# Kernel tuning notes

Measured on AMD Instinct MI355X. Metric: run time of the kernel, lower is better.

## Reference

```python
import math
import jax, jax.numpy as jnp
from jax import lax
import numpy as np

D_MODEL = 1024
BATCH = 4
SEQ = 8192
DEPTH = 2

D_MIX = D_MODEL
HEAD_DIM = 64
M_WIDTH = D_MIX // 2
M_HEAD_DIM = 128
M_HEADS = M_WIDTH // M_HEAD_DIM
M_CHUNK = 64
CONV_W = 4
B_WIDTH = D_MIX // 4
B_HEADS = B_WIDTH // HEAD_DIM
MOBA_BLOCK = 256
MOBA_TOPK = 3
N_WIDTH = D_MIX // 4
N_HEADS = N_WIDTH // HEAD_DIM
CMP_LEN = 32
CMP_STRIDE = 16
CMP_HIDDEN = 128
SEL_BLOCK = 64
SEL_TOPK = 16
WINDOW = 512
Q_BLOCK = 64
D_FF = 4 * D_MODEL
ROPE_THETA = 500000.0
ROT_DIM = HEAD_DIM // 4
NORM_EPS = 1e-6
NEG = -1e30
BIG = 1e9

SPLITS = ((M_WIDTH,) * 4 + (M_HEADS, M_HEADS)
          + (B_WIDTH,) * 3
          + (N_WIDTH,) + (HEAD_DIM,) * 6
          + (3 * N_HEADS,))
D_IN = sum(SPLITS)
SPLIT_POINTS = tuple(int(v) for v in np.cumsum(SPLITS)[:-1])


def rmsnorm(x, g):
    xf = x.astype(jnp.float32)
    y = xf * lax.rsqrt(jnp.mean(xf * xf, axis=-1, keepdims=True) + NORM_EPS)
    return (y * g.astype(jnp.float32)).astype(x.dtype)


def partial_rope(x):
    S = x.shape[-2]
    half = ROT_DIM // 2
    inv_freq = jnp.exp(-math.log(ROPE_THETA) * jnp.arange(half, dtype=jnp.float32) * (2.0 / ROT_DIM))
    ang = jnp.arange(S, dtype=jnp.float32)[:, None] * inv_freq[None, :]
    cos, sin = jnp.cos(ang), jnp.sin(ang)
    x1, x2, rest = x[..., :half], x[..., half:ROT_DIM], x[..., ROT_DIM:]
    return jnp.concatenate([x1 * cos - x2 * sin, x2 * cos + x1 * sin, rest], axis=-1)


def causal_conv(x, w):
    S = x.shape[1]
    xp = jnp.pad(x, ((0, 0), (CONV_W - 1, 0), (0, 0)))
    return sum(xp[:, j:j + S] * w[j] for j in range(CONV_W))


def masked_softmax(s, mask):
    p = jax.nn.softmax(jnp.where(mask, s, NEG), axis=-1)
    return jnp.where(mask, p, 0.0)


def mlstm(q, k, v, o_pre, i_pre, f_pre, norm_g):
    B, S, _ = q.shape
    NC, L, H, D = S // M_CHUNK, M_CHUNK, M_HEADS, M_HEAD_DIM

    def to_chunks(t):
        return t.reshape(B, NC, L, H, D).transpose(1, 0, 3, 2, 4)

    qc, kc, vc = to_chunks(q), to_chunks(k) * (D ** -0.5), to_chunks(v)
    lf = jax.nn.log_sigmoid(f_pre).reshape(B, NC, L, H).transpose(1, 0, 3, 2)
    li = i_pre.reshape(B, NC, L, H).transpose(1, 0, 3, 2)
    causal = jnp.tril(jnp.ones((L, L), dtype=bool))

    def step(carry, xs):
        C, n, m = carry
        qt, kt, vt, lft, lit = xs
        b = jnp.cumsum(lft, axis=-1)
        dmat = jnp.where(causal, b[..., :, None] - b[..., None, :] + lit[..., None, :], -jnp.inf)
        inter = b + m[..., None]
        m_t = jnp.maximum(inter, jnp.max(dmat, axis=-1))
        w_intra = jnp.exp(dmat - m_t[..., None])
        w_prev = jnp.exp(inter - m_t)
        s = jnp.einsum('bhtd,bhsd->bhts', qt, kt) * w_intra
        num = jnp.einsum('bhts,bhse->bhte', s, vt) + w_prev[..., None] * jnp.einsum('bhtd,bhde->bhte', qt, C)
        den = jnp.sum(s, axis=-1) + w_prev * jnp.einsum('bhtd,bhd->bht', qt, n)
        h = num / jnp.maximum(jnp.abs(den), jnp.exp(-m_t))[..., None]
        b_last = b[..., -1]
        g = b_last[..., None] - b + lit
        m_new = jnp.maximum(b_last + m, jnp.max(g, axis=-1))
        a = jnp.exp(b_last + m - m_new)
        w_s = jnp.exp(g - m_new[..., None])
        C = a[..., None, None] * C + jnp.einsum('bhs,bhsd,bhse->bhde', w_s, kt, vt)
        n = a[..., None] * n + jnp.einsum('bhs,bhsd->bhd', w_s, kt)
        return (C, n, m_new), h

    init = (jnp.zeros((B, H, D, D), jnp.float32), jnp.zeros((B, H, D), jnp.float32),
            jnp.zeros((B, H), jnp.float32))
    _, h = lax.scan(step, init, (qc, kc, vc, lf, li))
    h = h.transpose(1, 0, 3, 2, 4).reshape(B, S, H, D)
    h = rmsnorm(h, norm_g.reshape(H, D)).reshape(B, S, M_WIDTH)
    return jax.nn.sigmoid(o_pre) * h


def moba(q, k, v, q_g, k_g):
    B, S, _ = q.shape
    H, D, BS = B_HEADS, HEAD_DIM, MOBA_BLOCK
    heads = lambda t: t.reshape(B, S, H, D).transpose(0, 2, 1, 3)
    q = partial_rope(rmsnorm(heads(q), q_g))
    k = partial_rope(rmsnorm(heads(k), k_g))
    v = heads(v)
    NB = -(-S // BS)
    pad = NB * BS - S
    kp = jnp.pad(k, ((0, 0), (0, 0), (0, pad), (0, 0)))
    vp = jnp.pad(v, ((0, 0), (0, 0), (0, pad), (0, 0)))
    kb = kp.reshape(B, H, NB, BS, D)
    vb = vp.reshape(B, H, NB, BS, D)
    kmean = jnp.mean(kb, axis=3)
    topk = min(MOBA_TOPK, NB)
    scale = D ** -0.5
    gather = jax.vmap(jax.vmap(lambda blocks, idx: blocks[idx]))

    def block(j):
        t0 = j * Q_BLOCK
        tq = t0 + jnp.arange(Q_BLOCK)
        qj = lax.dynamic_slice_in_dim(q, t0, Q_BLOCK, axis=2)
        own = t0 // BS
        gs = jnp.einsum('bhqd,bhnd->bhqn', qj, kmean)
        gs = jnp.where(jnp.arange(NB) < own, gs, NEG)
        _, idx = lax.top_k(gs, topk)
        gk, gv = gather(kb, idx), gather(vb, idx)
        s_sel = jnp.einsum('bhqd,bhqrkd->bhqrk', qj, gk) * scale
        s_sel = jnp.where((jnp.arange(topk) < own)[:, None], s_sel, NEG).reshape(B, H, Q_BLOCK, topk * BS)
        ko = lax.dynamic_slice_in_dim(kp, own * BS, BS, axis=2)
        vo = lax.dynamic_slice_in_dim(vp, own * BS, BS, axis=2)
        s_own = jnp.einsum('bhqd,bhkd->bhqk', qj, ko) * scale
        s_own = jnp.where(own * BS + jnp.arange(BS)[None, :] <= tq[:, None], s_own, NEG)
        p = jax.nn.softmax(jnp.concatenate([s_sel, s_own], axis=-1), axis=-1)
        p_sel = p[..., :topk * BS].reshape(B, H, Q_BLOCK, topk, BS)
        p_own = p[..., topk * BS:]
        return (jnp.einsum('bhqrk,bhqrkd->bhqd', p_sel, gv)
                + jnp.einsum('bhqk,bhkd->bhqd', p_own, vo))

    out = lax.map(block, jnp.arange(S // Q_BLOCK))
    return out.transpose(1, 0, 3, 2, 4).reshape(B, S, B_WIDTH)


def nsa(q, kc, vc, ks, vs, kw, vw, g_pre, q_g, k_g, pe, w1, w2):
    B, S, _ = q.shape
    H, D = N_HEADS, HEAD_DIM
    scale = D ** -0.5
    q = rmsnorm(q.reshape(B, S, H, D), q_g).transpose(0, 2, 1, 3)
    qr = partial_rope(q)
    ks = partial_rope(rmsnorm(ks, k_g[1]))
    kw = partial_rope(rmsnorm(kw, k_g[2]))

    n_sub = CMP_LEN // CMP_STRIDE
    Nc = S // CMP_STRIDE - n_sub + 1

    def compress(t, pe_, w1_, w2_):
        c = t.reshape(B, S // CMP_STRIDE, CMP_STRIDE, D)
        blocks = jnp.concatenate([c[:, r:Nc + r] for r in range(n_sub)], axis=2) + pe_
        hid = jax.nn.silu(blocks.reshape(B, Nc, CMP_LEN * D) @ w1_)
        return hid @ w2_

    Kc = rmsnorm(compress(kc, pe[0], w1[0], w2[0]), k_g[0])
    Vc = compress(vc, pe[1], w1[1], w2[1])
    c_end = jnp.arange(Nc) * CMP_STRIDE + CMP_LEN - 1

    Nsel = S // SEL_BLOCK
    c_start = np.arange(Nc) * CMP_STRIDE
    s_start = np.arange(Nsel) * SEL_BLOCK
    overlap = jnp.asarray(((c_start[:, None] < s_start[None, :] + SEL_BLOCK)
                           & (c_start[:, None] + CMP_LEN > s_start[None, :])).astype(np.float32))
    ksb = ks.reshape(B, Nsel, SEL_BLOCK, D)
    vsb = vs.reshape(B, Nsel, SEL_BLOCK, D)
    ksel = min(SEL_TOPK, Nsel)
    gather_b = jax.vmap(lambda blocks, idx: blocks[idx])
    kw_pad = jnp.pad(kw, ((0, 0), (WINDOW, 0), (0, 0)))
    vw_pad = jnp.pad(vw, ((0, 0), (WINDOW, 0), (0, 0)))
    gates = jax.nn.sigmoid(g_pre).reshape(B, S, 3, H)

    def block(j):
        t0 = j * Q_BLOCK
        tq = t0 + jnp.arange(Q_BLOCK)
        qj = lax.dynamic_slice_in_dim(q, t0, Q_BLOCK, axis=2)
        qrj = lax.dynamic_slice_in_dim(qr, t0, Q_BLOCK, axis=2)
        s_c = jnp.einsum('bhqd,bcd->bhqc', qj, Kc) * scale
        p_c = masked_softmax(s_c, c_end[None, :] <= tq[:, None])
        o_c = jnp.einsum('bhqc,bcd->bhqd', p_c, Vc)
        imp = jnp.einsum('bhqc,cn->bqn', p_c, overlap)
        blk_q = tq // SEL_BLOCK
        jn = jnp.arange(Nsel)
        causal_blk = jn[None, :] <= blk_q[:, None]
        forced = causal_blk & ((jn[None, :] == 0) | (jn[None, :] >= blk_q[:, None] - 1))
        imp = jnp.where(forced, BIG, jnp.where(causal_blk, imp, NEG))
        _, sidx = lax.top_k(imp, ksel)
        gk, gv = gather_b(ksb, sidx), gather_b(vsb, sidx)
        pos = sidx[..., None] * SEL_BLOCK + jnp.arange(SEL_BLOCK)
        mask_s = (pos <= tq[None, :, None, None])[:, None]
        s_s = jnp.where(mask_s, jnp.einsum('bhqd,bqrkd->bhqrk', qrj, gk) * scale, NEG)
        p_s = jax.nn.softmax(s_s.reshape(B, H, Q_BLOCK, ksel * SEL_BLOCK), axis=-1)
        o_s = jnp.einsum('bhqrk,bqrkd->bhqd', p_s.reshape(B, H, Q_BLOCK, ksel, SEL_BLOCK), gv)
        kwj = lax.dynamic_slice_in_dim(kw_pad, t0, WINDOW + Q_BLOCK, axis=1)
        vwj = lax.dynamic_slice_in_dim(vw_pad, t0, WINDOW + Q_BLOCK, axis=1)
        posw = t0 - WINDOW + jnp.arange(WINDOW + Q_BLOCK)
        mask_w = ((posw[None, :] <= tq[:, None]) & (posw[None, :] > tq[:, None] - WINDOW)
                  & (posw[None, :] >= 0))
        s_w = jnp.where(mask_w, jnp.einsum('bhqd,bkd->bhqk', qrj, kwj) * scale, NEG)
        o_w = jnp.einsum('bhqk,bkd->bhqd', jax.nn.softmax(s_w, axis=-1), vwj)
        gj = lax.dynamic_slice_in_dim(gates, t0, Q_BLOCK, axis=1).transpose(0, 2, 3, 1)[..., None]
        return gj[:, 0] * o_c + gj[:, 1] * o_s + gj[:, 2] * o_w

    out = lax.map(block, jnp.arange(S // Q_BLOCK))
    return out.transpose(1, 0, 3, 2, 4).reshape(B, S, N_WIDTH)


def setup_inputs(seed: int = 0) -> dict:
    key = jax.random.key(seed)
    ks = jax.random.split(key, 20)
    nrm = lambda k, shape, s: jax.random.normal(k, shape, jnp.float32) * s
    L = DEPTH
    b_i = nrm(ks[2], (L, M_HEADS), 0.1)
    b_f = jnp.linspace(3.0, 6.0, M_HEADS, dtype=jnp.float32)[None, :] + nrm(ks[3], (L, M_HEADS), 0.1)
    return {
        "x": nrm(ks[0], (BATCH, SEQ, D_MODEL), 1.0),
        "w_in": nrm(ks[1], (L, D_MODEL, D_IN), D_MODEL ** -0.5),
        "b_if": jnp.concatenate([b_i, b_f], axis=-1),
        "conv_qk": nrm(ks[4], (L, CONV_W, 2 * M_WIDTH), CONV_W ** -0.5),
        "m_norm": 1.0 + nrm(ks[5], (L, M_WIDTH), 0.02),
        "moba_qk_norm": 1.0 + nrm(ks[6], (L, 2, HEAD_DIM), 0.02),
        "nsa_q_norm": 1.0 + nrm(ks[7], (L, HEAD_DIM), 0.02),
        "nsa_k_norm": 1.0 + nrm(ks[8], (L, 3, HEAD_DIM), 0.02),
# ... rest of the reference not shown
```

## Files before the change

### kernel.hip

```cpp
#include <hip/hip_runtime.h>
#include <hip/hip_cooperative_groups.h>
#include <cstdio>
#include <cstdint>
namespace cg = cooperative_groups;
namespace pg8 {
#define PG8_LAS __attribute__((address_space(3)))
typedef unsigned short bf16_t;
typedef short bf16x8 __attribute__((ext_vector_type(8)));
typedef float f32x4 __attribute__((ext_vector_type(4)));
typedef unsigned u32x4 __attribute__((ext_vector_type(4)));
constexpr int BM = 256, BK = 64, HALF = 128, HTB = HALF * BK * 2  , STAGE_BYTES = 8 * HTB, NXCD = 8, WGM = 8;

__host__ __device__ __forceinline__ int lds_byte(int r, int c) { const int st = (r >> 4) * 2 + (c >> 5), rr = r & 15, cc = c & 31, ob = rr * 64 + cc * 2; return st * 1024 + (ob ^ (((ob >> 9) & 1) << 5)); }
__host__ __device__ __forceinline__ void stage_rc(int b, int& R, int& C) { const int st = b / 1024, sb = b % 1024, swz = sb ^ (((sb >> 9) & 1) << 5); R = (st >> 1) * 16 + swz / 64; C = (st & 1) * 32 + (swz % 64) / 2; }
__host__ __device__ __forceinline__ int perm32(int rho) { const int n = rho >> 4, i = rho & 15; return 8 * (i >> 2) + 4 * n + (i & 3); }

struct Unit { int pm, pn; };
struct Gemm { const bf16_t* A; const bf16_t* Bt; int M, N, K; };

struct StaticOrder {
    int nM, nN, nwg, G, c;
    __host__ __device__ void init(int M, int N, int G_, int c_) { nM = M / BM; nN = N / BM; nwg = nM * nN; G = G_; c = c_; }
    __host__ __device__ bool next(int i, Unit& u) const {
        const long L = (long)i * G + c; if (L >= nwg) return false;
// ... 29 lines not shown
#pragma unroll
            for (int m = 0; m < 4; ++m) { const int row = row0 + ai * HALF + m * 16; bf16_t* rowp = O + (size_t)row * ldc + col0; const float rs = rsv[ai][m];
#pragma unroll
                for (int bj = 0; bj < 2; ++bj) { const f32x4 v0 = acc[ai][bj][m][0] * rs, v1 = acc[ai][bj][m][1] * rs;
                    u32x4 w; w.x = cvtpk_bf16(v0[0], v0[1]); w.y = cvtpk_bf16(v0[2], v0[3]); w.z = cvtpk_bf16(v1[0], v1[1]); w.w = cvtpk_bf16(v1[2], v1[3]);
                    *(u32x4*)(rowp + bj * HALF) = w;
                    const int c = col0 + bj * HALF - gate0;
                    if (c >= 0 && c < 32) { float* g = gates + (size_t)row * 32 + c; *(f32x4*)g = v0; *(f32x4*)(g + 4) = v1; } } }
    }
};
struct EpiRelu2 {
    static constexpr bool PERM = true, AFTER_DRAIN = false;
    bf16_t* O; int ldc; const unsigned long long* ssp;
    __device__ __forceinline__ void operator()(const f32x4 (&acc)[2][2][4][2], const Unit& u, int wr, int wc, int fr, int fq) const {
        const int row0 = u.pm * BM + wr * 64 + fr; const int col0 = u.pn * BM + wc * 32 + 8 * fq;
        float rsv[2][4];
#pragma unroll
        for (int ai = 0; ai < 2; ++ai)
#pragma unroll
            for (int m = 0; m < 4; ++m) rsv[ai][m] = row_rstd(ssp, row0 + ai * HALF + m * 16);
#pragma unroll
        for (int ai = 0; ai < 2; ++ai)
#pragma unroll
            for (int m = 0; m < 4; ++m) { const int row = row0 + ai * HALF + m * 16; bf16_t* rowp = O + (size_t)row * ldc + col0; const float rs = rsv[ai][m];
#pragma unroll
                for (int bj = 0; bj < 2; ++bj) { f32x4 v0 = acc[ai][bj][m][0] * rs, v1 = acc[ai][bj][m][1] * rs;
#pragma unroll
                    for (int e = 0; e < 4; ++e) { float a = v0[e] > 0.f ? v0[e] : 0.f; v0[e] = a * a; float b = v1[e] > 0.f ? v1[e] : 0.f; v1[e] = b * b; }
                    u32x4 w; w.x = cvtpk_bf16(v0[0], v0[1]); w.y = cvtpk_bf16(v0[2], v0[3]); w.z = cvtpk_bf16(v1[0], v1[1]); w.w = cvtpk_bf16(v1[2], v1[3]);
                    *(u32x4*)(rowp + bj * HALF) = w; } }
    }
};
struct EpiResid {
    static constexpr bool PERM = false, AFTER_DRAIN = false;
    const float* base; float* out; int ldc; bf16_t* xb; unsigned long long* ssp;
    __device__ __forceinline__ void operator()(const f32x4 (&acc)[2][2][4][2], const Unit& u, int wr, int wc, int fr, int fq) const {
        const int row0 = u.pm * BM + wr * 64 + fr; const int col0 = u.pn * BM + wc * 32 + 4 * fq;
#pragma unroll
        for (int ai = 0; ai < 2; ++ai)
#pragma unroll
            for (int m = 0; m < 4; ++m) { const int row = row0 + ai * HALF + m * 16; const size_t off = (size_t)row * ldc + col0; float ss = 0.f;
#pragma unroll
                for (int bj = 0; bj < 2; ++bj)
#pragma unroll
                    for (int n = 0; n < 2; ++n) { const size_t o = off + bj * HALF + n * 16; const f32x4 b = *(const f32x4*)(base + o); const f32x4 v = b + acc[ai][bj][m][n]; *(f32x4*)(out + o) = v;
                        if (xb) { ss += (v[0] * v[0] + v[1] * v[1]) + (v[2] * v[2] + v[3] * v[3]); typedef unsigned u32x2_ __attribute__((ext_vector_type(2)));
                            u32x2_ w; w.x = cvtpk_bf16(v[0], v[1]); w.y = cvtpk_bf16(v[2], v[3]); *(u32x2_*)(xb + o) = w; } }
                if (xb) { ss += swz_xor16(ss); ss = half_sum(ss); if (fq == 0) atomicAdd(ssp + row, (unsigned long long)(ss * 1048576.0f + 0.5f)); } }
    }
};

struct EpiAny {
    static constexpr bool AFTER_DRAIN = false;
    int kind; bool perm;
    bf16_t* O; int ldc; float* gates; int gate0; const float* base; float* out; bf16_t* xb; unsigned long long* ssp;
    __device__ __forceinline__ void operator()(const f32x4 (&acc)[2][2][4][2], const Unit& u, int wr, int wc, int fr, int fq) const {
        if (kind == 0) { EpiProj e{O, ldc, gates, gate0, ssp}; e(acc, u, wr, wc, fr, fq); }
        else if (kind == 1) { EpiRelu2 e{O, ldc, ssp}; e(acc, u, wr, wc, fr, fq); }
        else { EpiResid e{base, out, ldc, xb, ssp}; e(acc, u, wr, wc, fr, fq); }
    }
};
template <class Epi, class Sched, bool ALIGN_EPI = false, bool SP2 = false>
__device__ __forceinline__ void gemm_phase(PG8_LAS unsigned char* lds, const Gemm g, const Sched& S, const Epi& E, const int tid) {
    const int wid = __builtin_amdgcn_readfirstlane(tid >> 6), lane = tid & 63, wr = wid >> 2, wc = wid & 3, fr = lane & 15, fq = lane >> 4;
    const int K = g.K, nt = K / BK;
    unsigned voffA[2], voffB[2];
#pragma unroll
    for (int i = 0; i < 2; ++i) { int R, C; stage_rc(tid * 16 + i * 8192, R, C); const int Rb = E.perm ? ((R & ~31) + perm32(R & 31)) : R;
        voffA[i] = (unsigned)(R * K + C) * 2u; voffB[i] = (unsigned)(Rb * K + C) * 2u; }
    const size_t kstep = (size_t)(BK * 2);
    const size_t hstep = (size_t)HALF * K * 2;
    const size_t tstep = 2 * hstep;
    const unsigned ldsw = (unsigned)wid * 1024u;
    const int aoff = lds_byte(wr * 64 + fr, fq * 8), boff = lds_byte(wc * 32 + fr, fq * 8);
#define PG8_SA(b, h) (((b) * 2 + (h)) * HTB)
#define PG8_SB(b, h) ((4 + (b) * 2 + (h)) * HTB)
#define PG8_STAGE(bufoff, gbase, voff) do { _Pragma("unroll") for (int _i = 0; _i < 2; ++_i) \
        __builtin_amdgcn_global_load_lds((const unsigned*)((const char*)(gbase) + (voff)[_i]), (PG8_LAS unsigned*)(lds + (bufoff) + ldsw + _i * 8192), 16, 0, 0); } while (0)
#define PG8_LDA(dst, b, h) do { _Pragma("unroll") for (int m = 0; m < 4; ++m) _Pragma("unroll") for (int k = 0; k < 2; ++k) dst[m][k] = *(const PG8_LAS bf16x8*)(lds + PG8_SA(b, h) + aoff + m * 2048 + k * 1024); } while (0)
#define PG8_LDB(dst, b, h) do { _Pragma("unroll") for (int n = 0; n < 2; ++n) _Pragma("unroll") for (int k = 0; k < 2; ++k) dst[n][k] = *(const PG8_LAS bf16x8*)(lds + PG8_SB(b, h) + boff + n * 2048 + k * 1024); } while (0)
#define PG8_MMA(ai, bj, At, Bt) do { __builtin_amdgcn_s_setprio(1); _Pragma("unroll") for (int m = 0; m < 4; ++m) _Pragma("unroll") for (int n = 0; n < 2; ++n) _Pragma("unroll") for (int k = 0; k < 2; ++k) \
        acc[ai][bj][m][n] = __builtin_amdgcn_mfma_f32_16x16x32_bf16(Bt[n][k], At[m][k], acc[ai][bj][m][n], 0, 0, 0); __builtin_amdgcn_s_setprio(0); } while (0)
#define PG8_WAIT_V(n) asm volatile("s_waitcnt vmcnt(" #n ")" ::: "memory")
#define PG8_WAIT_L(n) asm volatile("s_waitcnt lgkmcnt(" #n ")" ::: "memory")
#define PG8_BAR __builtin_amdgcn_s_barrier()
#define PG8_SCHED __builtin_amdgcn_sched_barrier(0)
    Unit cur, nxt; int ui = 0;
    if (!S.next(0, cur)) return;
    f32x4 acc[2][2][4][2];
#pragma unroll
    for (int a = 0; a < 2; ++a)
#pragma unroll
// ... 128 lines not shown
    float r = fmaf(-k, 6.2831854820251465f, ang); r = fmaf(-k, -1.7484555314695172e-07f, r);
    c = __cosf(r); s = __sinf(r);
}


__device__ __forceinline__ float dot64(const bf16* __restrict__ kp, const float* q) {
    const uint4* k4 = (const uint4*)kp; float a = 0.f;
#pragma unroll
    for (int j = 0; j < 8; ++j) { const uint4 w = k4[j]; const unsigned ww[4] = {w.x, w.y, w.z, w.w};
#pragma unroll
        for (int e = 0; e < 4; ++e) { a = fmaf(q[8 * j + 2 * e], __builtin_bit_cast(float, ww[e] << 16), a); a = fmaf(q[8 * j + 2 * e + 1], __builtin_bit_cast(float, ww[e] & 0xffff0000u), a); } }
    return a;
}
__device__ __forceinline__ void dot64x4(const bf16* __restrict__ kp, const float (*q)[64], float (&a)[4]) {
    const uint4* k4 = (const uint4*)kp; a[0] = a[1] = a[2] = a[3] = 0.f;
#pragma unroll
    for (int j = 0; j < 8; ++j) { const uint4 w = k4[j]; const unsigned ww[4] = {w.x, w.y, w.z, w.w};
#pragma unroll
        for (int e = 0; e < 4; ++e) { const float k0 = __builtin_bit_cast(float, ww[e] << 16), k1 = __builtin_bit_cast(float, ww[e] & 0xffff0000u);
#pragma unroll
            for (int h = 0; h < 4; ++h) { a[h] = fmaf(q[h][8 * j + 2 * e], k0, a[h]); a[h] = fmaf(q[h][8 * j + 2 * e + 1], k1, a[h]); } } }
}

__host__ __device__ __forceinline__ int win_src(int n) {
    if (n < 2048) return n;
    if (n < 3456) return n + 8;
    if (n < 3464) return n - 3456 + 2048;
    if (n < 3476) return n;
    return -1;
}


typedef unsigned u32x4p __attribute__((ext_vector_type(4)));
__device__ __forceinline__ void ph_convert_w(const float* __restrict__ W, int K, int N, int NP, bf16* __restrict__ WT, int mode, int item, bool act, int t, float* tile  , const float* __restrict__ gk = nullptr) {
    const int nbx = NP / 64; const int n0 = (item % nbx) * 64, k0 = (item / nbx) * 64, c = t & 63, r = t >> 6;
    if (act) { const int src = mode ? win_src(n0 + c) : (n0 + c);
#pragma unroll
        for (int i = 0; i < 16; ++i) { const int k = r + 4 * i; tile[k * 65 + c] = (src >= 0) ? W[(size_t)(k0 + k) * N + src] * (gk ? gk[k0 + k] : 1.f) : 0.f; } }
    __syncthreads();
    if (act) { const int n = t >> 2, kc = (t & 3) * 16;
        u32x4p w0, w1;
#pragma unroll
        for (int e = 0; e < 4; ++e) { w0[e] = pg8::cvtpk_bf16(tile[(kc + 2 * e) * 65 + n], tile[(kc + 2 * e + 1) * 65 + n]); w1[e] = pg8::cvtpk_bf16(tile[(kc + 8 + 2 * e) * 65 + n], tile[(kc + 8 + 2 * e + 1) * 65 + n]); }
        u32x4p* dst = (u32x4p*)(WT + (size_t)(n0 + n) * K + k0 + kc); dst[0] = w0; dst[1] = w1; }
    __syncthreads();
}
__device__ __forceinline__ void ph_rmsnorm_row(const float* __restrict__ x, const float* __restrict__ g, bf16* __restrict__ H, int row, int lane) {
    const float4* xr = (const float4*)(x + (size_t)row * DM) + lane;
    float4 v[4]; float s = 0.f;
#pragma unroll
    for (int j = 0; j < 4; ++j) { v[j] = xr[64 * j]; s += v[j].x * v[j].x + v[j].y * v[j].y + v[j].z * v[j].z + v[j].w * v[j].w; }
    const float rstd = rsqrtf(wave_sum(s) * (1.f / DM) + EPS);
    uint2* o = (uint2*)(H + (size_t)row * DM) + lane;
#pragma unroll
    for (int j = 0; j < 4; ++j) { const float4 gg = ((const float4*)g)[lane + 64 * j];
        uint2 w; w.x = pg8::pk2bf(v[j].x * rstd * gg.x, v[j].y * rstd * gg.y); w.y = pg8::pk2bf(v[j].z * rstd * gg.z, v[j].w * rstd * gg.w); o[64 * j] = w; }
}
__device__ __forceinline__ void ph_x_row(const float* __restrict__ x, bf16* __restrict__ XB, unsigned long long* __restrict__ ssq, int row, int lane) {
    const float4* xr = (const float4*)(x + (size_t)row * DM) + lane;
    float4 v[4]; float s = 0.f;
#pragma unroll
    for (int j = 0; j < 4; ++j) { v[j] = xr[64 * j]; s += v[j].x * v[j].x + v[j].y * v[j].y + v[j].z * v[j].z + v[j].w * v[j].w; }
    s = wave_sum(s);
    uint2* o = (uint2*)(XB + (size_t)row * DM) + lane;
#pragma unroll
    for (int j = 0; j < 4; ++j) { uint2 w; w.x = pg8::cvtpk_bf16(v[j].x, v[j].y); w.y = pg8::cvtpk_bf16(v[j].z, v[j].w); o[64 * j] = w; }
    if (lane == 0) ssq[row] = (unsigned long long)(s * 1048576.0f + 0.5f);
}
__device__ __forceinline__ void ph_prep(bf16* __restrict__ P, const float* __restrict__ tab, const float* __restrict__ moba_g, const float* __restrict__ nsa_qg, const float* __restrict__ nsa_kg,
                                        float* __restrict__ kmean, int item, bool act, int t, float* red  ) {
    const int lane = t & 63, wid = t >> 6, tb = item % 128, kind = item / 128, rg = lane >> 3, dch = lane & 7;
    if (act) {
        int col; const float* g; bool rope;
        if (kind < 4) { col = C_BQ + kind * 64; g = moba_g; rope = true; }
        else if (kind < 8) { col = C_BK + (kind - 4) * 64; g = moba_g + 64; rope = true; }
        else if (kind < 12) { col = C_NQ + (kind - 8) * 64; g = nsa_qg; rope = false; }
        else if (kind == 12) { col = C_NKS; g = nsa_kg + 64; rope = true; }
        else { col = C_NKW; g = nsa_kg + 128; rope = true; }
        float gd[8];
#pragma unroll
        for (int e = 0; e < 8; ++e) gd[e] = g[dch * 8 + e];
        const int row0 = tb * 256 + wid * 64 + rg;
        u32x4p raw[8];
#pragma unroll
        for (int it = 0; it < 8; ++it) raw[it] = *(const u32x4p*)(P + (size_t)(row0 + it * 8) * DINP + col + dch * 8);
        float ks[8];
#pragma unroll
        for (int e = 0; e < 8; ++e) ks[e] = 0.f;
#pragma unroll
// ... 797 lines not shown
    __device__ __forceinline__ int tile_of(int i) const { return i == 0 ? jq : jq - nt + i; }
    __device__ __forceinline__ const bf16* kptr(int i) const { return Pk + (size_t)tile_of(i) * 64 * DINP; }
    __device__ __forceinline__ const bf16* vptr(int i) const { return Pv + (size_t)tile_of(i) * 64 * DINP; }
    __device__ __forceinline__ bool rowsel(int) const { return true; }
    __device__ __forceinline__ void mask(int i, f32x16& p0, f32x16& p1) const {
        const int tile = tile_of(i);
        if (tile == jq || tile + 8 == jq) { const int kbase = tile * 64;
#pragma unroll
            for (int r = 0; r < 16; ++r) { const int k0 = kbase + crow(r, hi);
                p0[r] = (k0 <= tq && k0 + 511 >= tq) ? p0[r] : NEGBIG; p1[r] = (k0 + 32 <= tq && k0 + 32 + 511 >= tq) ? p1[r] : NEGBIG; } }
    }
};
__device__ __forceinline__ void nsa_unit(const bf16* __restrict__ P, const float* __restrict__ G, const float* __restrict__ tab, const bf16* __restrict__ KVcb, const float* __restrict__ kgain  , bf16* __restrict__ MIX,
                                         int b, int jq, int tid, LAS unsigned char* lds) {
    asm volatile("" : "+v"(tid));
    NsaCtx c; c.b = b; c.jq = jq; c.tid = tid; c.lane = tid & 63; c.wid = __builtin_amdgcn_readfirstlane(tid >> 6); c.r32 = c.lane & 31; c.hi = c.lane >> 5;
    const int qi = c.r32 & 7, hh = c.r32 >> 3, hi = c.hi, lane = c.lane;
    c.tq = jq * 64 + c.wid * 8 + qi;
    c.Pb = P + (size_t)b * SEQ * DINP; c.Kcb = KVcb + (size_t)b * 512 * 64; c.Vcb = KVcb + ((size_t)NB + b) * 512 * 64;
    c.mk0 = c.mk1 = c.mk2 = c.mk3 = 0u;
    const size_t rowq = (size_t)b * SEQ + c.tq;
    bf16x8 qf[4];
#pragma unroll
    for (int ks = 0; ks < 4; ++ks) qf[ks] = scale_frag(*(const bf16x8*)(P + rowq * DINP + C_NQ + hh * 64 + ks * 16 + hi * 8), SCL2);
    const float g0 = sigmoidf_(G[rowq * 32 + 8 + hh]);
    { LAS float* gl = (LAS float*)(lds + NSA_SM_OFF + 1024); gl[tid] = sigmoidf_(G[rowq * 32 + 12 + hh]); gl[512 + tid] = sigmoidf_(G[rowq * 32 + 16 + hh]); }
    f32x16 a0, a1;
    {
        const int ncvmax = min(4 * jq + 3, NCMP), nct = (ncvmax + 63) >> 6;
        f32x16 o0, o1;
#pragma unroll
        for (int r = 0; r < 16; ++r) { o0[r] = zf_(); o1[r] = o0[r]; }
        float m = NEGBIG, l = 0.f;
        nsa_tiles<0>(c, lds, qf, nct, o0, o1, m, l, 0.f);
        l += shx<32>(l);
        const float pre = (l > 0.f) ? rcpf_(l) : 0.f;
        nsa_tiles<1>(c, lds, qf, nct, o0, o1, m, l, pre);
#pragma unroll
        for (int r = 0; r < 16; ++r) { a0[r] = g0 * o0[r]; a1[r] = g0 * o1[r]; }
    }
    {
        LAS unsigned* sm = (LAS unsigned*)(lds + NSA_SM_OFF);
        for (int q = 0; q < 8; ++q) {
            LAS const float* S4 = (LAS const float*)(lds + NSA_S4_OFF) + (c.wid * 8 + q) * 128; LAS const float* L4 = (LAS const float*)(lds + NSA_L4_OFF) + (c.wid * 8 + q) * 128;
            float v0, v1;
            { const int n = lane; const bool causal = n <= jq, forced = causal && (n == 0 || n >= jq - 1);
              float im = 0.f; if (causal) { im = S4[n]; if (n > 0) im += L4[n - 1]; }
              v0 = forced ? 1e9f : (causal ? im : -1e30f); }
            { const int n = lane + 64; const bool causal = n <= jq, forced = causal && (n >= jq - 1);
              float im = 0.f; if (causal) { im = S4[n] + L4[n - 1]; }
              v1 = forced ? 1e9f : (causal ? im : -1e30f); }
            const unsigned b0_ = __float_as_uint(v0), b1_ = __float_as_uint(v1);
            const unsigned u0 = b0_ ^ ((b0_ >> 31) ? 0xFFFFFFFFu : 0x80000000u), u1 = b1_ ^ ((b1_ >> 31) ? 0xFFFFFFFFu : 0x80000000u);
            unsigned T = 0u;
#pragma unroll
            for (int bit = 31; bit >= 0; --bit) { const unsigned cand = T | (1u << bit);
                const int cn = __popcll(__ballot(u0 >= cand)) + __popcll(__ballot(u1 >= cand));
                if (cn >= 16) T = cand; }
            const unsigned long long g0b = __ballot(u0 > T), g1b = __ballot(u1 > T), e0b = __ballot(u0 == T), e1b = __ballot(u1 == T);
            const int rem = 16 - (__popcll(g0b) + __popcll(g1b));
            const unsigned long long ltm = (1ull << lane) - 1ull;
            const unsigned long long sel0 = g0b | __ballot(u0 == T && __popcll(e0b & ltm) < rem);
            const unsigned long long sel1 = g1b | __ballot(u1 == T && __popcll(e0b) + __popcll(e1b & ltm) < rem);
            if (lane == 0) { sm[(c.wid * 8 + q) * 4 + 0] = (unsigned)sel0; sm[(c.wid * 8 + q) * 4 + 1] = (unsigned)(sel0 >> 32); sm[(c.wid * 8 + q) * 4 + 2] = (unsigned)sel1; sm[(c.wid * 8 + q) * 4 + 3] = (unsigned)(sel1 >> 32); }
        }
        __builtin_amdgcn_s_waitcnt(0xc07f); __builtin_amdgcn_wave_barrier();
        c.mk0 = sm[(c.wid * 8 + qi) * 4 + 0]; c.mk1 = sm[(c.wid * 8 + qi) * 4 + 1]; c.mk2 = sm[(c.wid * 8 + qi) * 4 + 2]; c.mk3 = sm[(c.wid * 8 + qi) * 4 + 3];
    }
    LAS float* stash = (LAS float*)(lds + NSA_S4_OFF) + c.wid * 1024 + lane;
    LAS float* stash2 = (LAS float*)(lds + NSA_L4_OFF) + c.wid * 1024 + lane;
#pragma unroll
    for (int r = 0; r < 16; ++r) { stash[r * 64] = a0[r]; stash2[r * 64] = a1[r]; }
    {
        const u32x4v qw = __builtin_bit_cast(u32x4v, qf[0]); u32x4v w;
#pragma unroll
        for (int e = 0; e < 4; ++e) {
            float y[2];
#pragma unroll
            for (int k = 0; k < 2; ++k) { const int j = 2 * e + k; const float x = k ? __builtin_bit_cast(float, qw[e] & 0xffff0000u) : __builtin_bit_cast(float, qw[e] << 16); const float other = shx<32>(x);
                const float cs = tab[c.tq * 16 + j], sn = tab[c.tq * 16 + 8 + j]; y[k] = hi ? (x * cs + other * sn) : (x * cs - other * sn); }
            w[e] = cvtpk(y[0], y[1]);
        }
        qf[0] = __builtin_bit_cast(bf16x8, w);
    }
    {
        f32x16 o0, o1;
#pragma unroll
        for (int r = 0; r < 16; ++r) { o0[r] = zf_(); o1[r] = o0[r]; }
        float l = 0.f;
        NsaSelPol pol; pol.nt = jq + 1; pol.nmask = 1; pol.stride = DINP; pol.jq = jq; pol.tq = c.tq; pol.hi = hi; pol.mlo = (unsigned long long)c.mk0 | ((unsigned long long)c.mk1 << 32); pol.mhi = (unsigned long long)c.mk2 | ((unsigned long long)c.mk3 << 32); pol.Pk = c.Pb + C_NKS; pol.Pv = c.Pb + C_NVS;
        attn_pipe(pol, lds, qf, row_negm(qf, gain_kmax(kgain + 64, lane)), o0, o1, l, tid);
        l += shx<32>(l);
        int t2 = tid; asm volatile("" : "+v"(t2));
        const float sc = ((LAS const float*)(lds + NSA_SM_OFF + 1024))[t2] * rcpf_(l);
        LAS float* st1 = (LAS float*)(lds + NSA_S4_OFF) + (t2 >> 6) * 1024 + (t2 & 63); LAS float* st2 = (LAS float*)(lds + NSA_L4_OFF) + (t2 >> 6) * 1024 + (t2 & 63);
#pragma unroll
        for (int r = 0; r < 16; ++r) { st1[r * 64] = fmaf(sc, o0[r], st1[r * 64]); st2[r * 64] = fmaf(sc, o1[r], st2[r * 64]); }
    }
    {
        f32x16 o0, o1;
#pragma unroll
        for (int r = 0; r < 16; ++r) { o0[r] = zf_(); o1[r] = o0[r]; }
        float l = 0.f;
        NsaWinPol pol; pol.nt = (jq < 8 ? jq : 8) + 1; pol.nmask = 2; pol.stride = DINP; pol.jq = jq; pol.tq = c.tq; pol.hi = hi; pol.Pk = c.Pb + C_NKW; pol.Pv = c.Pb + C_NVW;
        attn_pipe(pol, lds, qf, row_negm(qf, gain_kmax(kgain + 128, lane)), o0, o1, l, tid);
        l += shx<32>(l);
        int t2 = tid; asm volatile("" : "+v"(t2));
        const float sc = ((LAS const float*)(lds + NSA_SM_OFF + 1024))[512 + t2] * rcpf_(l);
        LAS const float* st1 = (LAS const float*)(lds + NSA_S4_OFF) + (t2 >> 6) * 1024 + (t2 & 63); LAS const float* st2 = (LAS const float*)(lds + NSA_L4_OFF) + (t2 >> 6) * 1024 + (t2 & 63);
#pragma unroll
        for (int r = 0; r < 16; ++r) { a0[r] = fmaf(sc, o0[r], st1[r * 64]); a1[r] = fmaf(sc, o1[r], st2[r * 64]); }
    }
    int t3 = tid; asm volatile("" : "+v"(t3));
    const int ln3 = t3 & 63, r3 = ln3 & 31;
    bf16* op = MIX + ((size_t)b * SEQ + jq * 64 + (t3 >> 6) * 8 + (r3 & 7)) * DM + 768 + (r3 >> 3) * 64 + 4 * (ln3 >> 5);
#pragma unroll
    for (int g = 0; g < 4; ++g) {
        uint2 w0, w1;
        w0.x = cvtpk(a0[4 * g], a0[4 * g + 1]); w0.y = cvtpk(a0[4 * g + 2], a0[4 * g + 3]);
        w1.x = cvtpk(a1[4 * g], a1[4 * g + 1]); w1.y = cvtpk(a1[4 * g + 2], a1[4 * g + 3]);
        *(uint2*)(op + 8 * g) = w0; *(uint2*)(op + 32 + 8 * g) = w1;
    }
}


constexpr int MQ_PITCH = 272, MV_PITCH = 320;
constexpr int ML_G_OFF = 0;
constexpr int ML_Q_OFF = 4096;
constexpr int ML_K_OFF = ML_Q_OFF + 64 * MQ_PITCH;
constexpr int ML_V_OFF = ML_K_OFF + 64 * MV_PITCH;
constexpr int ML_END = ML_V_OFF + 64 * MV_PITCH;
static_assert(ML_END <= 131072, "mlstm LDS");
constexpr float KSCALE = 0.08838834764831845f;

__device__ __forceinline__ void qk2_rows(const bf16* __restrict__ P, const float* __restrict__ cw, bf16* __restrict__ QK2, int bid, int G, int tid) {
    asm volatile("" : "+v"(tid));
    const int ch = tid & 127, c0 = ch * 8;
// ... 562 lines not shown
#define DUP_MOBA 1
#endif
#ifndef DUP_NSA
#define DUP_NSA 1
#endif
#ifndef DUP_M3
#define DUP_M3 1
#endif
#ifndef DUP_CMP
#define DUP_CMP 1
#endif
struct Params { const float* in[16]; float* out; unsigned char* ws; };
static_assert(sizeof(Params) == 18 * 8, "kernarg layout: in[k] at 8k, out at 128, ws at 136");
constexpr int LDS_BYTES = 147456;

__global__ void __launch_bounds__(512, 2) hybrid_fwd(Params prm) {
    extern __shared__ __attribute__((aligned(16))) unsigned char lds[];
    cg::grid_group grid = cg::this_grid();
    constexpr int NPH = 1 + DEPTH * 8;
    volatile LAS unsigned* xst = (volatile LAS unsigned*)((LAS unsigned char*)lds + 131072 + 1024);
    if (threadIdx.x < 2) xst[threadIdx.x] = 0u;
    __syncthreads();
    (void)xcd_barrier_post((unsigned*)(prm.ws + WS_BAR), xst);
    for (int ph = 0; ph < NPH; ++ph) {
        int tid = threadIdx.x; asm volatile("" : "+v"(tid));
        int G = gridDim.x, bid = blockIdx.x; asm volatile("" : "+s"(G), "+s"(bid));
#define PH_LOCALS const int half = tid >> 8, t256 = tid & 255, lane = tid & 63, wid = __builtin_amdgcn_readfirstlane(tid >> 6); unsigned char* smh = lds + half * 65536; \
        const int vb = bid * 2 + half, NVB = G * 2, gwv = bid * 8 + wid, NGW = G * 8; (void)lane; (void)smh; (void)vb; (void)NVB; (void)gwv; (void)NGW; (void)t256;
        const __attribute__((address_space(4))) unsigned char* ka = (const __attribute__((address_space(4))) unsigned char*)__builtin_amdgcn_kernarg_segment_ptr(); asm volatile("" : "+s"(ka));
#define KARG(T_, off) (*(T_ const __attribute__((address_space(4)))*)(ka + (off)))
#define IN(k) KARG(const float*, 8 * (k))
        unsigned char* ws = KARG(unsigned char*, 8 * 17); float* out = KARG(float*, 8 * 16);
        bf16* Wb = (bf16*)(ws + WS_W); bf16* HM = (bf16*)(ws + WS_HM); float* Gt = (float*)(ws + WS_G); float* tab = (float*)(ws + WS_TAB); float* kmean = (float*)(ws + WS_KMEAN);
        float* KVc = (float*)(ws + WS_KVC); float* nst = (float*)(ws + WS_NST); float* dec = (float*)(ws + WS_DEC); bf16* KVcb = (bf16*)(ws + WS_KVCB); bf16* W1t = (bf16*)(ws + WS_W1T); float* C1 = (float*)(ws + WS_C1); bf16* P = (bf16*)(ws + WS_P); bf16* CT = (bf16*)(ws + WS_C); unsigned* SELB = (unsigned*)(ws + WS_SELB); int* CNTQ = (int*)(ws + WS_CNTQ); unsigned char* LISTG = ws + WS_LISTG; bf16* QK2 = (bf16*)(ws + WS_C + 64 * MiB); bf16* XB = QK2  ; unsigned long long* SSA = (unsigned long long*)(ws + WS_SSP); unsigned long long* SSB = SSA + T;     bf16* U = (bf16*)(ws + WS_U);
        const int l = ph == 0 ? 0 : (ph - 1) / 8, j = ph == 0 ? -1 : (ph - 1) % 8;
        const float* x = IN(0);
        const float* xin = l == 0 ? x : out;
        const bf16* WinT = Wb + l * W_LAYER; const bf16* WoT = WinT + (size_t)DINP * DM; const bf16* W1T = WoT + (size_t)DM * DM; const bf16* W2T = W1T + (size_t)DFF * DM;
        if (ph == 0) {
            PH_LOCALS
            const float* w_in = IN(1); const float* w_out = IN(11); const float* w_ff1 = IN(14); const float* w_ff2 = IN(15);
            for (int rep = 0; rep < DUP_PRO; ++rep) {
            for (int ll = 0; ll < DEPTH; ++ll) {
                bf16* WinT_ = Wb + ll * W_LAYER; bf16* WoT_ = WinT_ + (size_t)DINP * DM; bf16* W1T_ = WoT_ + (size_t)DM * DM; bf16* W2T_ = W1T_ + (size_t)DFF * DM;
                for (int mt = 0; mt < 4; ++mt) {
                    const float* W; int K, N, NP, mode; bf16* WT;
                    const float* gk = nullptr;
                    if (mt == 0) { W = w_in + (size_t)ll * DM * DIN; K = DM; N = DIN; NP = DINP; WT = WinT_; mode = 1; gk = IN(12) + ll * DM; }
                    else if (mt == 1) { W = w_out + (size_t)ll * DM * DM; K = DM; N = DM; NP = DM; WT = WoT_; mode = 0; }
                    else if (mt == 2) { W = w_ff1 + (size_t)ll * DM * DFF; K = DM; N = DFF; NP = DFF; WT = W1T_; mode = 0; gk = IN(13) + ll * DM; }
                    else { W = w_ff2 + (size_t)ll * DFF * DM; K = DFF; N = DM; NP = DM; WT = W2T_; mode = 0; }
                    const int nit = (NP / 64) * (K / 64);
                    for (int it0 = 0; it0 < nit; it0 += NVB) { const int it = it0 + vb; ph_convert_w(W, K, N, NP, WT, mode, it, it < nit, t256, (float*)smh, gk); }
                }
            }
            for (int lk = 0; lk < DEPTH * 2; ++lk) {
                const int nit = 2 * 32;
                for (int it0 = 0; it0 < nit; it0 += NVB) { const int it = it0 + vb; ph_convert_w(IN(9) + (size_t)lk * 2048 * 128, 2048, 128, 128, W1t + (size_t)lk * 128 * 2048, 0, it, it < nit, t256, (float*)smh); }
            }
            for (int it = bid; it < 64; it += G) cmp_c1_item(IN(8), IN(9), C1, it, tid, (LAS unsigned char*)lds);
            for (int i = bid * 512 + tid; i < SEQ * 8; i += G * 512) { const int pos = i >> 3, f = i & 7;
                float c_, s_; rope_cs(pos, f, c_, s_);
                tab[pos * 16 + f] = c_; tab[pos * 16 + 8 + f] = s_; }
            for (int row = gwv; row < T; row += 2 * NGW) { ph_x_row(x, XB, SSA, row, lane); if (row + NGW < T) ph_x_row(x, XB, SSA, row + NGW, lane); }
            }
        } else if (j == 0 || j >= 5) {
            pg8::Gemm g; pg8::EpiAny E; int N; const bool last = (l + 1 == DEPTH);
            if (j == 0) { g = pg8::Gemm{XB, WinT, T, DINP, DM}; N = DINP; E = pg8::EpiAny{0, true, P, DINP, Gt, C_GATE, nullptr, nullptr, nullptr, SSA}; }
            else if (j == 5) { g = pg8::Gemm{HM, WoT, T, DM, DM}; N = DM; E = pg8::EpiAny{2, false, nullptr, DM, nullptr, 0, xin, out, XB, SSB}; }
            else if (j == 6) { g = pg8::Gemm{XB, W1T, T, DFF, DM}; N = DFF; E = pg8::EpiAny{1, true, U, DFF, nullptr, 0, nullptr, nullptr, nullptr, SSB}; }
            else { g = pg8::Gemm{U, W2T, T, DM, DFF}; N = DM; E = pg8::EpiAny{2, false, nullptr, DM, nullptr, 0, out, out, last ? nullptr : XB, SSA}; }
            pg8::StaticOrder S; S.init(T, N, G, bid);
            for (int rep = 0; rep < ((j == 0 || j == 6) ? DUP_GEMM : 1); ++rep) pg8::gemm_phase<pg8::EpiAny, pg8::StaticOrder, true, true>((PG8_LAS unsigned char*)lds, g, S, E, tid);
        } else if (j == 1) {
            PH_LOCALS
            for (int rep = 0; rep < DUP_CMP; ++rep) for (int it = bid; it < 128; it += G) compress_item(P, W1t + (size_t)l * 2 * 128 * 2048, C1 + l * 256, IN(10) + (size_t)l * 2 * 128 * 64, IN(7) + l * 192, KVcb, it, tid, (LAS unsigned char*)lds);
            for (int it0 = 0; it0 < 128 * 14; it0 += NVB) { const int it = it0 + vb; ph_prep(P, tab, IN(5) + l * 128, IN(6) + l * 64, IN(7) + l * 192, kmean, it, it < 128 * 14, t256, (float*)smh); }
            for (int rep = 0; rep < DUP_QK2; ++rep) qk2_rows(P, IN(3) + (size_t)l * 4 * 1024, QK2, bid, G, tid);
            { unsigned long long z64 = 0ull; asm volatile("" : "+v"(z64)); for (int i = bid * 512 + tid; i < 2 * T; i += G * 512) SSA[i] = z64; }
        } else if (j == 2) {
            for (int rep = 0; rep < DUP_M1; ++rep) ml256_m1_phase(P, QK2, Gt, IN(2) + l * 8, CT, nst, dec, bid, G, tid, (LAS unsigned char*)lds);
            for (int u = bid; u < 512; u += G) moba_gate_item(P, kmean, SELB, CNTQ, LISTG, u >> 7, (u >> 5) & 3, u & 31, tid, (LAS unsigned char*)lds);
        } else if (j == 3) {
            for (int it = bid; it < 16 * 9; it += G) ml256_scan(CT, nst, dec, it, tid);
            for (int rep = 0; rep < DUP_MOBA; ++rep) moba_kv_phase(P, SELB, CNTQ, LISTG, IN(5) + l * 128 + 64, bid, G, tid, (LAS unsigned char*)lds);
            for (int rep = 0; rep < DUP_NSA; ++rep) for (int pu = bid; pu < 256; pu += G) { const int b_ = pu >> 6, s = pu & 63;
                nsa_unit(P, Gt, tab, KVcb, IN(7) + l * 192, HM, b_, 127 - s, tid, (LAS unsigned char*)lds); nsa_unit(P, Gt, tab, KVcb, IN(7) + l * 192, HM, b_, s, tid, (LAS unsigned char*)lds); }
        } else {
            { const float kmx = gain_kmax(IN(5) + l * 128 + 64, tid & 63);
              for (int pu = bid; pu < 256; pu += G) { const int bh = pu >> 4, s = pu & 15;
                  moba_merge_unit(P, SELB, kmx, HM, bh >> 2, bh & 3, 31 - s, tid, (LAS unsigned char*)lds); moba_merge_unit(P, SELB, kmx, HM, bh >> 2, bh & 3, s, tid, (LAS unsigned char*)lds); } }
            for (int rep = 0; rep < DUP_M3; ++rep) ml256_m3_phase(P, QK2, Gt, IN(2) + l * 8, CT, nst, IN(4) + l * 512, HM, bid, G, tid, (LAS unsigned char*)lds);
        }
        if (ph + 1 < NPH) { if (ph == 0) grid.sync(); else { XcdBarrier xbar; xbar.bar = (unsigned*)(ws + WS_BAR); xbar.x = xb_xcc_id(); xbar.st = xst; xcd_barrier(xbar); } }
    }
#undef IN
#undef KARG
#undef PH_LOCALS
}

extern "C" void kernel_launch(void* const* d_in, const int* in_sizes, int n_in, void* d_out, int out_size, void* d_ws, size_t ws_size, hipStream_t stream) {
    static int grid = 0;
    if (grid == 0) {
        if (n_in != 16 || in_sizes[0] != T * DM || out_size != T * DM || ws_size < WS_END) { fprintf(stderr, "kernel_launch: unexpected shapes / workspace %zu < %zu\n", ws_size, (size_t)WS_END); grid = -1; return; }
// ... 17 lines not shown
```

Measured before the change: 3.175 ms.

## Keep residual stream in bf16 and software-pipeline weight conversion loads

The residual epilogue now reads the running residual from the bf16 XB buffer instead of an fp32 base array. It writes fp32 output only on the final layer and otherwise updates XB in place with the sum of squares. Workspace aliasing moves QK2 into the output buffer. Weight conversion prefetches the next tile's global loads while the current tile is transposed through shared memory. This cuts fp32 residual traffic and hides load latency in setup, but accumulating the residual in bf16 loses precision. Probe blocks behind #ifdef are added but off by default.

```diff
diff --git a/kernel.hip b/kernel.hip
--- a/kernel.hip
+++ b/kernel.hip
@@ -85,21 +85,25 @@
     }
 };
 struct EpiResid {
-    static constexpr bool PERM = false, AFTER_DRAIN = false;
-    const float* base; float* out; int ldc; bf16_t* xb; unsigned long long* ssp;
+    static constexpr bool PERM = true, AFTER_DRAIN = false;
+    float* out; int ldc; bf16_t* xb; unsigned long long* ssp;
     __device__ __forceinline__ void operator()(const f32x4 (&acc)[2][2][4][2], const Unit& u, int wr, int wc, int fr, int fq) const {
-        const int row0 = u.pm * BM + wr * 64 + fr; const int col0 = u.pn * BM + wc * 32 + 4 * fq;
+        const int row0 = u.pm * BM + wr * 64 + fr; const int col0 = u.pn * BM + wc * 32 + 8 * fq;
 #pragma unroll
         for (int ai = 0; ai < 2; ++ai)
 #pragma unroll
             for (int m = 0; m < 4; ++m) { const int row = row0 + ai * HALF + m * 16; const size_t off = (size_t)row * ldc + col0; float ss = 0.f;
 #pragma unroll
-                for (int bj = 0; bj < 2; ++bj)
-#pragma unroll
-                    for (int n = 0; n < 2; ++n) { const size_t o = off + bj * HALF + n * 16; const f32x4 b = *(const f32x4*)(base + o); const f32x4 v = b + acc[ai][bj][m][n]; *(f32x4*)(out + o) = v;
-                        if (xb) { ss += (v[0] * v[0] + v[1] * v[1]) + (v[2] * v[2] + v[3] * v[3]); typedef unsigned u32x2_ __attribute__((ext_vector_type(2)));
-                            u32x2_ w; w.x = cvtpk_bf16(v[0], v[1]); w.y = cvtpk_bf16(v[2], v[3]); *(u32x2_*)(xb + o) = w; } }
-                if (xb) { ss += swz_xor16(ss); ss = half_sum(ss); if (fq == 0) atomicAdd(ssp + row, (unsigned long long)(ss * 1048576.0f + 0.5f)); } }
+                for (int bj = 0; bj < 2; ++bj) { const size_t o = off + bj * HALF; const u32x4 b = *(const u32x4*)(xb + o);
+                    f32x4 v0, v1;
+                    v0[0] = __uint_as_float(b.x << 16) + acc[ai][bj][m][0][0]; v0[1] = __uint_as_float(b.x & 0xffff0000u) + acc[ai][bj][m][0][1];
+                    v0[2] = __uint_as_float(b.y << 16) + acc[ai][bj][m][0][2]; v0[3] = __uint_as_float(b.y & 0xffff0000u) + acc[ai][bj][m][0][3];
+                    v1[0] = __uint_as_float(b.z << 16) + acc[ai][bj][m][1][0]; v1[1] = __uint_as_float(b.z & 0xffff0000u) + acc[ai][bj][m][1][1];
+                    v1[2] = __uint_as_float(b.w << 16) + acc[ai][bj][m][1][2]; v1[3] = __uint_as_float(b.w & 0xffff0000u) + acc[ai][bj][m][1][3];
+                    if (out) { *(f32x4*)(out + o) = v0; *(f32x4*)(out + o + 4) = v1; }
+                    else { ss += ((v0[0] * v0[0] + v0[1] * v0[1]) + (v0[2] * v0[2] + v0[3] * v0[3])) + ((v1[0] * v1[0] + v1[1] * v1[1]) + (v1[2] * v1[2] + v1[3] * v1[3]));
+                        u32x4 w; w.x = cvtpk_bf16(v0[0], v0[1]); w.y = cvtpk_bf16(v0[2], v0[3]); w.z = cvtpk_bf16(v1[0], v1[1]); w.w = cvtpk_bf16(v1[2], v1[3]); *(u32x4*)(xb + o) = w; } }
+                if (!out) { ss += swz_xor16(ss); ss = half_sum(ss); if (fq == 0) atomicAdd(ssp + row, (unsigned long long)(ss * 1048576.0f + 0.5f)); } }
     }
 };
 
@@ -110,7 +114,7 @@
     __device__ __forceinline__ void operator()(const f32x4 (&acc)[2][2][4][2], const Unit& u, int wr, int wc, int fr, int fq) const {
         if (kind == 0) { EpiProj e{O, ldc, gates, gate0, ssp}; e(acc, u, wr, wc, fr, fq); }
         else if (kind == 1) { EpiRelu2 e{O, ldc, ssp}; e(acc, u, wr, wc, fr, fq); }
-        else { EpiResid e{base, out, ldc, xb, ssp}; e(acc, u, wr, wc, fr, fq); }
+        else { EpiResid e{out, ldc, xb, ssp}; e(acc, u, wr, wc, fr, fq); }
     }
 };
 template <class Epi, class Sched, bool ALIGN_EPI = false, bool SP2 = false>
@@ -305,29 +309,29 @@
 
 
 typedef unsigned u32x4p __attribute__((ext_vector_type(4)));
-__device__ __forceinline__ void ph_convert_w(const float* __restrict__ W, int K, int N, int NP, bf16* __restrict__ WT, int mode, int item, bool act, int t, float* tile  , const float* __restrict__ gk = nullptr) {
+__device__ __forceinline__ void cw_load(float (&v)[16], const float* __restrict__ W, int N, int NP, int mode, int item, int t, const float* __restrict__ gk) {
     const int nbx = NP / 64; const int n0 = (item % nbx) * 64, k0 = (item / nbx) * 64, c = t & 63, r = t >> 6;
-    if (act) { const int src = mode ? win_src(n0 + c) : (n0 + c);
-#pragma unroll
-        for (int i = 0; i < 16; ++i) { const int k = r + 4 * i; tile[k * 65 + c] = (src >= 0) ? W[(size_t)(k0 + k) * N + src] * (gk ? gk[k0 + k] : 1.f) : 0.f; } }
-    __syncthreads();
-    if (act) { const int n = t >> 2, kc = (t & 3) * 16;
-        u32x4p w0, w1;
-#pragma unroll
-        for (int e = 0; e < 4; ++e) { w0[e] = pg8::cvtpk_bf16(tile[(kc + 2 * e) * 65 + n], tile[(kc + 2 * e + 1) * 65 + n]); w1[e] = pg8::cvtpk_bf16(tile[(kc + 8 + 2 * e) * 65 + n], tile[(kc + 8 + 2 * e + 1) * 65 + n]); }
-        u32x4p* dst = (u32x4p*)(WT + (size_t)(n0 + n) * K + k0 + kc); dst[0] = w0; dst[1] = w1; }
-    __syncthreads();
-}
-__device__ __forceinline__ void ph_rmsnorm_row(const float* __restrict__ x, const float* __restrict__ g, bf16* __restrict__ H, int row, int lane) {
-    const float4* xr = (const float4*)(x + (size_t)row * DM) + lane;
-    float4 v[4]; float s = 0.f;
-#pragma unroll
-    for (int j = 0; j < 4; ++j) { v[j] = xr[64 * j]; s += v[j].x * v[j].x + v[j].y * v[j].y + v[j].z * v[j].z + v[j].w * v[j].w; }
-    const float rstd = rsqrtf(wave_sum(s) * (1.f / DM) + EPS);
-    uint2* o = (uint2*)(H + (size_t)row * DM) + lane;
-#pragma unroll
-    for (int j = 0; j < 4; ++j) { const float4 gg = ((const float4*)g)[lane + 64 * j];
-        uint2 w; w.x = pg8::pk2bf(v[j].x * rstd * gg.x, v[j].y * rstd * gg.y); w.y = pg8::pk2bf(v[j].z * rstd * gg.z, v[j].w * rstd * gg.w); o[64 * j] = w; }
+    const int src = mode ? win_src(n0 + c) : (n0 + c);
+#pragma unroll
+    for (int i = 0; i < 16; ++i) { const int k = r + 4 * i; v[i] = (src >= 0) ? W[(size_t)(k0 + k) * N + src] * (gk ? gk[k0 + k] : 1.f) : 0.f; }
+}
+__device__ __forceinline__ void ph_convert_mat(const float* __restrict__ W, int K, int N, int NP, bf16* __restrict__ WT, int mode, int vb, int NVB, int t, float* tile, const float* __restrict__ gk = nullptr) {
+    const int nit = (NP / 64) * (K / 64), nbx = NP / 64, c = t & 63, r = t >> 6;
+    float v[16];
+    if (vb < nit) cw_load(v, W, N, NP, mode, vb, t, gk);
+    for (int it0 = 0; it0 < nit; it0 += NVB) { const int it = it0 + vb; const bool act = it < nit;
+        if (act) {
+#pragma unroll
+            for (int i = 0; i < 16; ++i) tile[(r + 4 * i) * 65 + c] = v[i]; }
+        if (it + NVB < nit) cw_load(v, W, N, NP, mode, it + NVB, t, gk);
+        __syncthreads();
+        if (act) { const int n0 = (it % nbx) * 64, k0 = (it / nbx) * 64, n = t >> 2, kc = (t & 3) * 16;
+            u32x4p w0, w1;
+#pragma unroll
+            for (int e = 0; e < 4; ++e) { w0[e] = pg8::cvtpk_bf16(tile[(kc + 2 * e) * 65 + n], tile[(kc + 2 * e + 1) * 65 + n]); w1[e] = pg8::cvtpk_bf16(tile[(kc + 8 + 2 * e) * 65 + n], tile[(kc + 8 + 2 * e + 1) * 65 + n]); }
+            u32x4p* dst = (u32x4p*)(WT + (size_t)(n0 + n) * K + k0 + kc); dst[0] = w0; dst[1] = w1; }
+        __syncthreads();
+    }
 }
 __device__ __forceinline__ void ph_x_row(const float* __restrict__ x, bf16* __restrict__ XB, unsigned long long* __restrict__ ssq, int row, int lane) {
     const float4* xr = (const float4*)(x + (size_t)row * DM) + lane;
@@ -1191,6 +1195,9 @@
 #pragma unroll
         for (int r = 0; r < 16; ++r) { o0[r] = zf_(); o1[r] = o0[r]; }
         float m = NEGBIG, l = 0.f;
+#ifdef PROBE_CMP
+        { f32x16 t0 = o0, t1 = o1; float tm = m, tl = l; nsa_tiles<0>(c, lds, qf, nct, t0, t1, tm, tl, 0.f); tl += shx<32>(tl); nsa_tiles<1>(c, lds, qf, nct, t0, t1, tm, tl, tl > 0.f ? rcpf_(tl) : 0.f); asm volatile("" :: "v"(t0), "v"(t1)); }
+#endif
         nsa_tiles<0>(c, lds, qf, nct, o0, o1, m, l, 0.f);
         l += shx<32>(l);
         const float pre = (l > 0.f) ? rcpf_(l) : 0.f;
@@ -1248,6 +1255,11 @@
         for (int r = 0; r < 16; ++r) { o0[r] = zf_(); o1[r] = o0[r]; }
         float l = 0.f;
         NsaSelPol pol; pol.nt = jq + 1; pol.nmask = 1; pol.stride = DINP; pol.jq = jq; pol.tq = c.tq; pol.hi = hi; pol.mlo = (unsigned long long)c.mk0 | ((unsigned long long)c.mk1 << 32); pol.mhi = (unsigned long long)c.mk2 | ((unsigned long long)c.mk3 << 32); pol.Pk = c.Pb + C_NKS; pol.Pv = c.Pb + C_NVS;
+#ifdef PROBE_SEL
+        { attn_pipe(pol, lds, qf, row_negm(qf, gain_kmax(kgain + 64, lane)), o0, o1, l, tid); asm volatile("" : "+v"(o0), "+v"(o1), "+v"(l));
+#pragma unroll
+          for (int r = 0; r < 16; ++r) { o0[r] = zf_(); o1[r] = o0[r]; } l = zf_(); }
+#endif
         attn_pipe(pol, lds, qf, row_negm(qf, gain_kmax(kgain + 64, lane)), o0, o1, l, tid);
         l += shx<32>(l);
         int t2 = tid; asm volatile("" : "+v"(t2));
@@ -1262,6 +1274,11 @@
         for (int r = 0; r < 16; ++r) { o0[r] = zf_(); o1[r] = o0[r]; }
         float l = 0.f;
         NsaWinPol pol; pol.nt = (jq < 8 ? jq : 8) + 1; pol.nmask = 2; pol.stride = DINP; pol.jq = jq; pol.tq = c.tq; pol.hi = hi; pol.Pk = c.Pb + C_NKW; pol.Pv = c.Pb + C_NVW;
+#ifdef PROBE_WIN
+        { attn_pipe(pol, lds, qf, row_negm(qf, gain_kmax(kgain + 128, lane)), o0, o1, l, tid); asm volatile("" : "+v"(o0), "+v"(o1), "+v"(l));
+#pragma unroll
+          for (int r = 0; r < 16; ++r) { o0[r] = zf_(); o1[r] = o0[r]; } l = zf_(); }
+#endif
         attn_pipe(pol, lds, qf, row_negm(qf, gain_kmax(kgain + 128, lane)), o0, o1, l, tid);
         l += shx<32>(l);
         int t2 = tid; asm volatile("" : "+v"(t2));
@@ -1890,10 +1907,9 @@
 #define IN(k) KARG(const float*, 8 * (k))
         unsigned char* ws = KARG(unsigned char*, 8 * 17); float* out = KARG(float*, 8 * 16);
         bf16* Wb = (bf16*)(ws + WS_W); bf16* HM = (bf16*)(ws + WS_HM); float* Gt = (float*)(ws + WS_G); float* tab = (float*)(ws + WS_TAB); float* kmean = (float*)(ws + WS_KMEAN);
-        float* KVc = (float*)(ws + WS_KVC); float* nst = (float*)(ws + WS_NST); float* dec = (float*)(ws + WS_DEC); bf16* KVcb = (bf16*)(ws + WS_KVCB); bf16* W1t = (bf16*)(ws + WS_W1T); float* C1 = (float*)(ws + WS_C1); bf16* P = (bf16*)(ws + WS_P); bf16* CT = (bf16*)(ws + WS_C); unsigned* SELB = (unsigned*)(ws + WS_SELB); int* CNTQ = (int*)(ws + WS_CNTQ); unsigned char* LISTG = ws + WS_LISTG; bf16* QK2 = (bf16*)(ws + WS_C + 64 * MiB); bf16* XB = QK2  ; unsigned long long* SSA = (unsigned long long*)(ws + WS_SSP); unsigned long long* SSB = SSA + T;     bf16* U = (bf16*)(ws + WS_U);
+        float* KVc = (float*)(ws + WS_KVC); float* nst = (float*)(ws + WS_NST); float* dec = (float*)(ws + WS_DEC); bf16* KVcb = (bf16*)(ws + WS_KVCB); bf16* W1t = (bf16*)(ws + WS_W1T); float* C1 = (float*)(ws + WS_C1); bf16* P = (bf16*)(ws + WS_P); bf16* CT = (bf16*)(ws + WS_C); unsigned* SELB = (unsigned*)(ws + WS_SELB); int* CNTQ = (int*)(ws + WS_CNTQ); unsigned char* LISTG = ws + WS_LISTG; bf16* QK2 = (bf16*)out  ; bf16* XB = (bf16*)(ws + WS_C + 64 * MiB)  ; unsigned long long* SSA = (unsigned long long*)(ws + WS_SSP); unsigned long long* SSB = SSA + T;     bf16* U = (bf16*)(ws + WS_U);
         const int l = ph == 0 ? 0 : (ph - 1) / 8, j = ph == 0 ? -1 : (ph - 1) % 8;
         const float* x = IN(0);
-        const float* xin = l == 0 ? x : out;
         const bf16* WinT = Wb + l * W_LAYER; const bf16* WoT = WinT + (size_t)DINP * DM; const bf16* W1T = WoT + (size_t)DM * DM; const bf16* W2T = W1T + (size_t)DFF * DM;
         if (ph == 0) {
             PH_LOCALS
@@ -1908,13 +1924,11 @@
                     else if (mt == 1) { W = w_out + (size_t)ll * DM * DM; K = DM; N = DM; NP = DM; WT = WoT_; mode = 0; }
                     else if (mt == 2) { W = w_ff1 + (size_t)ll * DM * DFF; K = DM; N = DFF; NP = DFF; WT = W1T_; mode = 0; gk = IN(13) + ll * DM; }
                     else { W = w_ff2 + (size_t)ll * DFF * DM; K = DFF; N = DM; NP = DM; WT = W2T_; mode = 0; }
-                    const int nit = (NP / 64) * (K / 64);
-                    for (int it0 = 0; it0 < nit; it0 += NVB) { const int it = it0 + vb; ph_convert_w(W, K, N, NP, WT, mode, it, it < nit, t256, (float*)smh, gk); }
+                    ph_convert_mat(W, K, N, NP, WT, mode, vb, NVB, t256, (float*)smh, gk);
                 }
             }
             for (int lk = 0; lk < DEPTH * 2; ++lk) {
-                const int nit = 2 * 32;
-                for (int it0 = 0; it0 < nit; it0 += NVB) { const int it = it0 + vb; ph_convert_w(IN(9) + (size_t)lk * 2048 * 128, 2048, 128, 128, W1t + (size_t)lk * 128 * 2048, 0, it, it < nit, t256, (float*)smh); }
+                ph_convert_mat(IN(9) + (size_t)lk * 2048 * 128, 2048, 128, 128, W1t + (size_t)lk * 128 * 2048, 0, vb, NVB, t256, (float*)smh);
             }
             for (int it = bid; it < 64; it += G) cmp_c1_item(IN(8), IN(9), C1, it, tid, (LAS unsigned char*)lds);
             for (int i = bid * 512 + tid; i < SEQ * 8; i += G * 512) { const int pos = i >> 3, f = i & 7;
@@ -1925,9 +1939,9 @@
         } else if (j == 0 || j >= 5) {
             pg8::Gemm g; pg8::EpiAny E; int N; const bool last = (l + 1 == DEPTH);
             if (j == 0) { g = pg8::Gemm{XB, WinT, T, DINP, DM}; N = DINP; E = pg8::EpiAny{0, true, P, DINP, Gt, C_GATE, nullptr, nullptr, nullptr, SSA}; }
-            else if (j == 5) { g = pg8::Gemm{HM, WoT, T, DM, DM}; N = DM; E = pg8::EpiAny{2, false, nullptr, DM, nullptr, 0, xin, out, XB, SSB}; }
+            else if (j == 5) { g = pg8::Gemm{HM, WoT, T, DM, DM}; N = DM; E = pg8::EpiAny{2, true, nullptr, DM, nullptr, 0, nullptr, nullptr, XB, SSB}; }
             else if (j == 6) { g = pg8::Gemm{XB, W1T, T, DFF, DM}; N = DFF; E = pg8::EpiAny{1, true, U, DFF, nullptr, 0, nullptr, nullptr, nullptr, SSB}; }
-            else { g = pg8::Gemm{U, W2T, T, DM, DFF}; N = DM; E = pg8::EpiAny{2, false, nullptr, DM, nullptr, 0, out, out, last ? nullptr : XB, SSA}; }
+            else { g = pg8::Gemm{U, W2T, T, DM, DFF}; N = DM; E = pg8::EpiAny{2, true, nullptr, DM, nullptr, 0, nullptr, last ? out : nullptr, XB, SSA}; }
             pg8::StaticOrder S; S.init(T, N, G, bid);
             for (int rep = 0; rep < ((j == 0 || j == 6) ? DUP_GEMM : 1); ++rep) pg8::gemm_phase<pg8::EpiAny, pg8::StaticOrder, true, true>((PG8_LAS unsigned char*)lds, g, S, E, tid);
         } else if (j == 1) {
```

Result: faster. 3.046 ms (-4.1%).
